# Kernel tuning notes

Measured on AMD Instinct MI355X. Metric: run time of the kernel, lower is better.

The kernel has to match this reference:

```python
import jax, jax.numpy as jnp
from jax import lax
import numpy as np

D_MODEL = 1024
BATCH = 4
SEQ = 4096
DEPTH = 1

N_MEM = 256
EPS = 1e-6
NEG = -1e30
ML_HEADS = 4
ML_DH = 128
ML_WIDTH = ML_HEADS * ML_DH
ML_CHUNK = 64
ML_CONV = 4
NSA_HEADS = 8
NSA_KV = 2
NSA_DH = 64
NSA_WIDTH = NSA_HEADS * NSA_DH
NSA_KV_WIDTH = NSA_KV * NSA_DH
CMP_LEN = 32
CMP_STRIDE = 16
CMP_HIDDEN = 256
SEL_LEN = 64
SEL_TOP = 16
WINDOW = 512
Q_BLOCK = 128
FORCE_BONUS = 1e3
XA_HEADS = 4
XA_DH = 128
XA_WIDTH = XA_HEADS * XA_DH
N_BRANCH = 3
BRANCH_WIDTH = 512
D_FF = 4 * D_MODEL
IN_SPLITS = (ML_WIDTH, ML_WIDTH, ML_WIDTH, ML_WIDTH, ML_HEADS, ML_HEADS,
             NSA_WIDTH, NSA_KV_WIDTH, NSA_KV_WIDTH, NSA_KV_WIDTH, NSA_KV_WIDTH, NSA_KV_WIDTH, NSA_KV_WIDTH,
             3 * NSA_HEADS, XA_WIDTH, N_BRANCH * D_MODEL)
D_IN = 4 * ML_WIDTH + 2 * ML_HEADS + NSA_WIDTH + 6 * NSA_KV_WIDTH + 3 * NSA_HEADS + XA_WIDTH + N_BRANCH * D_MODEL
ML_F_OFF = 4 * ML_WIDTH + ML_HEADS


def rmsnorm(x, g):
    xf = x.astype(jnp.float32)
    y = xf * lax.rsqrt(jnp.mean(xf * xf, axis=-1, keepdims=True) + EPS)
    return (y * g.astype(jnp.float32)).astype(x.dtype)


def alibi_slopes(n):
    return jnp.asarray(2.0 ** (-8.0 * np.arange(1, n + 1) / n), dtype=jnp.float32)


def causal_dwconv(x, w):
    K = w.shape[0]
    T = x.shape[1]
    xp = jnp.pad(x, ((0, 0), (K - 1, 0), (0, 0)))
    y = xp[:, K - 1:K - 1 + T] * w[0]
    for j in range(1, K):
        y = y + xp[:, K - 1 - j:K - 1 - j + T] * w[j]
    return y


def mlstm_chunkwise(q, k, v, i_pre, f_pre):
    f32 = jnp.float32
    B, T, H, Dh = q.shape
    L = ML_CHUNK
    NC = T // L
    def chunks(a):
        return a.astype(f32).reshape(B, NC, L, H, Dh).transpose(0, 3, 1, 2, 4)
    qc, kc, vc = chunks(q), chunks(k) * (Dh ** -0.5), chunks(v)
    li = i_pre.astype(f32).reshape(B, NC, L, H).transpose(0, 3, 1, 2)
    lf = jax.nn.log_sigmoid(f_pre.astype(f32)).reshape(B, NC, L, H).transpose(0, 3, 1, 2)
    b = jnp.cumsum(lf, axis=-1)
    g = b[..., -1]
    causal = np.tril(np.ones((L, L), dtype=bool))
    logD = jnp.where(causal, b[..., :, None] - b[..., None, :] + li[..., None, :], -jnp.inf)
    w_end = g[..., None] - b + li
    m_loc = jnp.max(w_end, axis=-1)
    e = jnp.exp(w_end - m_loc[..., None])
    A = jnp.einsum('bhcs,bhcsk,bhcsv->bhckv', e, kc, vc)
    nA = jnp.einsum('bhcs,bhcsk->bhck', e, kc)

    def step(carry, xs):
        C, n, m = carry
        g_c, m_c, A_c, nA_c = xs
        m_new = jnp.maximum(g_c + m, m_c)
        a = jnp.exp(g_c + m - m_new)
        bb = jnp.exp(m_c - m_new)
        C_new = a[..., None, None] * C + bb[..., None, None] * A_c
        n_new = a[..., None] * n + bb[..., None] * nA_c
        return (C_new, n_new, m_new), (C, n, m)

    init = (jnp.zeros((B, H, Dh, Dh), f32), jnp.zeros((B, H, Dh), f32), jnp.zeros((B, H), f32))
    xs = (jnp.moveaxis(g, 2, 0), jnp.moveaxis(m_loc, 2, 0), jnp.moveaxis(A, 2, 0), jnp.moveaxis(nA, 2, 0))
    _, (C_prev, n_prev, m_prev) = lax.scan(step, init, xs)
    C_prev = jnp.moveaxis(C_prev, 0, 2)
    n_prev = jnp.moveaxis(n_prev, 0, 2)
    m_prev = jnp.moveaxis(m_prev, 0, 2)
    inter_log = b + m_prev[..., None]
    m_t = jnp.maximum(inter_log, jnp.max(logD, axis=-1))
    S = jnp.einsum('bhctd,bhcsd->bhcts', qc, kc) * jnp.exp(logD - m_t[..., None])
    sc = jnp.exp(inter_log - m_t)
    num = jnp.einsum('bhcts,bhcsv->bhctv', S, vc) + sc[..., None] * jnp.einsum('bhctk,bhckv->bhctv', qc, C_prev)
    den = jnp.sum(S, axis=-1) + sc * jnp.einsum('bhctk,bhck->bhct', qc, n_prev)
    h = num / jnp.maximum(jnp.abs(den), jnp.exp(-m_t))[..., None]
    return h.transpose(0, 2, 3, 1, 4).reshape(B, T, H, Dh)


def compress_blocks(kv, pe, w1, w2):
    B, T, G, dh = kv.shape
    nb = (T - CMP_LEN) // CMP_STRIDE + 1
    idx = np.arange(nb)[:, None] * CMP_STRIDE + np.arange(CMP_LEN)[None, :]
    blk = kv[:, idx] + pe[:, None, :]
    blk = blk.transpose(0, 1, 3, 2, 4).reshape(B, nb, G, CMP_LEN * dh)
    return jax.nn.gelu(blk @ w1) @ w2


def nsa_attention(q, kc, vc, ks, vs, kw, vw, gates):
    f32 = jnp.float32
    B, T, H, dh = q.shape
    G = kc.shape[2]
    R = H // G
    nbc = kc.shape[1]
    nbs = T // SEL_LEN
    topn = min(SEL_TOP, nbs)
    scale = dh ** -0.5
    slopes = alibi_slopes(H).reshape(G, R)
    cmp_end = jnp.asarray(np.arange(nbc) * CMP_STRIDE + CMP_LEN - 1, jnp.int32)
    cs = np.arange(nbc) * CMP_STRIDE
    js = np.arange(nbs) * SEL_LEN
    overlap = jnp.asarray(((cs[:, None] < js[None, :] + SEL_LEN) & (cs[:, None] + CMP_LEN > js[None, :])).astype(np.float32))
    qg = q.astype(f32).reshape(B, T, G, R, dh)
    gg = gates.astype(f32).reshape(B, T, G, R, 3)
    kc = kc.astype(f32)
    vc = vc.astype(f32)
    ks_blk = ks.astype(f32).reshape(B, nbs, SEL_LEN, G, dh).transpose(0, 3, 1, 2, 4)
    vs_blk = vs.astype(f32).reshape(B, nbs, SEL_LEN, G, dh).transpose(0, 3, 1, 2, 4)
    kw_pad = jnp.pad(kw.astype(f32), ((0, 0), (WINDOW, 0), (0, 0), (0, 0)))
    vw_pad = jnp.pad(vw.astype(f32), ((0, 0), (WINDOW, 0), (0, 0), (0, 0)))
    b_ix = jnp.arange(B)[:, None, None, None]
    g_ix = jnp.arange(G)[None, None, :, None]
    blk_ids = jnp.arange(nbs)

    def one_block(c):
        t0 = c * Q_BLOCK
        qb = lax.dynamic_slice_in_dim(qg, t0, Q_BLOCK, axis=1) * scale
        gb = lax.dynamic_slice_in_dim(gg, t0, Q_BLOCK, axis=1)
        tpos = t0 + jnp.arange(Q_BLOCK)
        dist_c = tpos[:, None] - cmp_end[None, :]
        s_c = jnp.einsum('bqgrd,bngd->bqgrn', qb, kc) - slopes[:, :, None] * dist_c[:, None, None, :]
        ok_c = (dist_c >= 0)[:, None, None, :]
        p_c = jax.nn.softmax(jnp.where(ok_c, s_c, NEG), axis=-1) * ok_c
        o_c = jnp.einsum('bqgrn,bngd->bqgrd', p_c, vc)
        imp = jnp.einsum('bqgrn,nj->bqgj', p_c, overlap)
        cur = tpos // SEL_LEN
        sel_ok = (blk_ids[None, :] <= cur[:, None])[:, None, :]
        forced = ((blk_ids[None, :] == 0) | (blk_ids[None, :] == cur[:, None]) | (blk_ids[None, :] == cur[:, None] - 1))[:, None, :]
        score = jnp.where(sel_ok, imp + jnp.where(forced, FORCE_BONUS, 0.0), NEG)
        _, idx = lax.top_k(score, topn)
        k_sel = ks_blk[b_ix, g_ix, idx].reshape(B, Q_BLOCK, G, topn * SEL_LEN, dh)
        v_sel = vs_blk[b_ix, g_ix, idx].reshape(B, Q_BLOCK, G, topn * SEL_LEN, dh)
        kpos = (idx[..., None] * SEL_LEN + jnp.arange(SEL_LEN)).reshape(B, Q_BLOCK, G, topn * SEL_LEN)
        dist_s = tpos[None, :, None, None] - kpos
        s_s = jnp.einsum('bqgrd,bqgkd->bqgrk', qb, k_sel) - slopes[None, None, :, :, None] * dist_s[:, :, :, None, :]
        ok_s = (dist_s >= 0)[:, :, :, None, :]
        p_s = jax.nn.softmax(jnp.where(ok_s, s_s, NEG), axis=-1)
        o_s = jnp.einsum('bqgrk,bqgkd->bqgrd', p_s, v_sel)
        k_win = lax.dynamic_slice_in_dim(kw_pad, t0, Q_BLOCK + WINDOW, axis=1)
        v_win = lax.dynamic_slice_in_dim(vw_pad, t0, Q_BLOCK + WINDOW, axis=1)
        wpos = t0 - WINDOW + jnp.arange(Q_BLOCK + WINDOW)
        dist_w = tpos[:, None] - wpos[None, :]
        ok_w = ((dist_w >= 0) & (dist_w < WINDOW) & (wpos[None, :] >= 0))[:, None, None, :]
        s_w = jnp.einsum('bqgrd,bkgd->bqgrk', qb, k_win) - slopes[:, :, None] * dist_w[:, None, None, :]
        p_w = jax.nn.softmax(jnp.where(ok_w, s_w, NEG), axis=-1)
        o_w = jnp.einsum('bqgrk,bkgd->bqgrd', p_w, v_win)
        return gb[..., 0:1] * o_c + gb[..., 1:2] * o_s + gb[..., 2:3] * o_w

    out = lax.map(one_block, jnp.arange(T // Q_BLOCK))
    return jnp.moveaxis(out, 0, 1).reshape(B, T, H * dh)


def memory_cross_attention(q, mem_n, w_mem_kv):
    f32 = jnp.float32
    B, T, _ = q.shape
    M = mem_n.shape[1]
    kv = mem_n @ w_mem_kv
    mk, mv = jnp.split(kv, 2, axis=-1)
    qh = q.astype(f32).reshape(B, T, XA_HEADS, XA_DH) * (XA_DH ** -0.5)
    mk = mk.astype(f32).reshape(B, M, XA_HEADS, XA_DH)
    mv = mv.astype(f32).reshape(B, M, XA_HEADS, XA_DH)
    p = jax.nn.softmax(jnp.einsum('bthd,bmhd->bhtm', qh, mk), axis=-1)
    return jnp.einsum('bhtm,bmhd->bthd', p, mv).reshape(B, T, XA_WIDTH)


def hybrid_layer(h, mem, g_mix, w_in, b_in, ml_conv, ml_norm_g, cmp_pe, cmp_w1, cmp_w2,
                 g_mem, w_mem_kv, w_branch, w_out, g_ffn, w_ff1, w_ff2):
    f32 = jnp.float32
    B, T, _ = h.shape
    dt = h.dtype
    u = rmsnorm(h, g_mix)
    proj = u @ w_in + b_in
    splits = [int(s) for s in np.cumsum(IN_SPLITS)[:-1]]
    (ml_q, ml_k, ml_v, ml_o, ml_i, ml_f, ns_q, ns_kc, ns_vc, ns_ks, ns_vs, ns_kw, ns_vw,
     ns_g, xa_q, mg) = jnp.split(proj, splits, axis=-1)
    qk = jax.nn.silu(causal_dwconv(jnp.concatenate([ml_q, ml_k], axis=-1), ml_conv))
    mq, mk = jnp.split(qk, 2, axis=-1)
    hml = mlstm_chunkwise(mq.reshape(B, T, ML_HEADS, ML_DH), mk.reshape(B, T, ML_HEADS, ML_DH),
                          ml_v.reshape(B, T, ML_HEADS, ML_DH), ml_i, ml_f)
    hml = (hml * lax.rsqrt(jnp.mean(hml * hml, axis=-1, keepdims=True) + EPS)).reshape(B, T, ML_WIDTH)
    y_ml = (jax.nn.sigmoid(ml_o.astype(f32)) * hml * ml_norm_g.astype(f32)).astype(dt)
    kc = compress_blocks(ns_kc.reshape(B, T, NSA_KV, NSA_DH), cmp_pe[0], cmp_w1[0], cmp_w2[0])
    vc = compress_blocks(ns_vc.reshape(B, T, NSA_KV, NSA_DH), cmp_pe[1], cmp_w1[1], cmp_w2[1])
    y_nsa = nsa_attention(ns_q.reshape(B, T, NSA_HEADS, NSA_DH), kc, vc,
                          ns_ks.reshape(B, T, NSA_KV, NSA_DH), ns_vs.reshape(B, T, NSA_KV, NSA_DH),
                          ns_kw.reshape(B, T, NSA_KV, NSA_DH), ns_vw.reshape(B, T, NSA_KV, NSA_DH),
                          jax.nn.sigmoid(ns_g)).astype(dt)
    y_xa = memory_cross_attention(xa_q, rmsnorm(mem, g_mem), w_mem_kv).astype(dt)
    ys = jnp.stack([y_ml, y_nsa, y_xa], axis=2)
    ups = jnp.einsum('btjc,jcd->btjd', ys, w_branch)
    gates = jax.nn.sigmoid(mg.reshape(B, T, N_BRANCH, D_MODEL))
    merged = jnp.sum(gates * ups, axis=2)
    h = h + merged @ w_out
    a = rmsnorm(h, g_ffn) @ w_ff1
    return h + jnp.square(jax.nn.relu(a)) @ w_ff2


def setup_inputs(seed: int = 0) -> dict:
    key = jax.random.key(seed)
# ... rest of the reference not shown
```

## Files before the change

kernel.hip:

```cpp
#include <hip/hip_runtime.h>
#include <hip/hip_cooperative_groups.h>
#include <cstdio>
namespace cg = cooperative_groups;
#include <stdint.h>

typedef unsigned short bf16_t;
__device__ __forceinline__ float bf2f(bf16_t v) { return __uint_as_float(((unsigned)v) << 16); }
__device__ __forceinline__ bf16_t f2bf(float f) { unsigned u = __float_as_uint(f); return (bf16_t)((u + 0x7fffu + ((u >> 16) & 1u)) >> 16); }

constexpr int NB = 4, T = 4096, M = NB * T, D = 1024, DIN = 6944, FF = 4096;
constexpr float EPS = 1e-6f;
constexpr int C_MLI = 2048, C_NSG = 3336, C_MG = 3872;
constexpr int P_MLQ = 0, P_MLK = 512, P_MLV = 1024, P_MLO = 1536, P_NSQ = 2048, P_KC = 2560, P_VC = 2688, P_KS = 2816, P_VS = 2944, P_KW = 3072, P_VW = 3200, P_XAQ = 3328, PW = 3840;
constexpr size_t MiB = 1u << 20;
constexpr size_t WS_U = 40 * MiB;
constexpr size_t WS_P = 72 * MiB;
constexpr size_t WS_Y = 192 * MiB;
constexpr size_t WS_AFFN = 200 * MiB;
constexpr size_t WS_S32 = 240 * MiB;
constexpr size_t WS_MEMN = 242 * MiB;
constexpr size_t WS_MEMKV = 244 * MiB;
constexpr size_t WS_KC = 246 * MiB;
constexpr size_t WS_VC = 246 * MiB + 512 * 1024;
constexpr size_t WS_NA = 247 * MiB;
// ... 264 lines not shown
            PG8_LDB(B1, 1, 1); PG8_STAGE(PG8_SB(1, 0), b3, voffB);
            PG8_BAR; PG8_WAIT_L(0); PG8_MMA(0, 1, At, B1); PG8_BAR;
            PG8_LDA(At, 1, 1); PG8_STAGE(PG8_SA(1, 0), a3, voffA);
            PG8_BAR; PG8_WAIT_L(0); PG8_MMA(1, 0, At, B0); PG8_BAR; PG8_SCHED;
            PG8_STAGE(PG8_SB(1, 1), b3 + hstep, voffB);
            PG8_WAIT_V(6); PG8_BAR; PG8_MMA(1, 1, At, B1); PG8_BAR;
            }
        }
        if constexpr (ALIGN_EPI) { if (wr == 0) PG8_BAR; }
        if constexpr (!Epi::AFTER_DRAIN) { E(acc, cur, wr, wc, fr, fq); S.done(cur); }
        if (!has_next) break;
#pragma unroll
        for (int a = 0; a < 2; ++a)
#pragma unroll
            for (int b = 0; b < 2; ++b)
#pragma unroll
                for (int m = 0; m < 4; ++m)
#pragma unroll
                    for (int n = 0; n < 2; ++n) acc[a][b][m][n] = (f32x4){0.f, 0.f, 0.f, 0.f};
        cur = nxt; cA = nA; cB = nB; ++ui;
        if constexpr (ALIGN_EPI) { if (wr == 1) PG8_BAR; }
    }
    PG8_WAIT_V(0);
    if constexpr (!ALIGN_EPI) { if (wr == 0) PG8_BAR; }
    PG8_BAR;
    if constexpr (Epi::AFTER_DRAIN) { E.fused(acc, cur, wr, wc, fr, fq, lds, wid, lane); S.done(cur); }
#undef PG8_SA
#undef PG8_SB
#undef PG8_STAGE
#undef PG8_LDA
#undef PG8_LDB
#undef PG8_MMA
#undef PG8_WAIT_V
#undef PG8_WAIT_L
#undef PG8_BAR
#undef PG8_SCHED
}
}

namespace nsa {
#define NLAS __attribute__((address_space(3)))
typedef short bf16x8 __attribute__((ext_vector_type(8)));
typedef short s16x4 __attribute__((ext_vector_type(4)));
typedef short v4i16_t __attribute__((ext_vector_type(4)));
typedef float f32x4 __attribute__((ext_vector_type(4)));
typedef unsigned u32x4 __attribute__((ext_vector_type(4)));
typedef unsigned u32x2 __attribute__((ext_vector_type(2)));
typedef unsigned long long u64;
constexpr int RS = 144, TILE_B = 64 * RS;
constexpr float LOG2E = 1.4426950408889634f;
constexpr int L_KB0 = 0, L_VB0 = TILE_B, L_KB1 = 2 * TILE_B, L_VB1 = 3 * TILE_B, L_CK = 4 * TILE_B, L_CV = 8 * TILE_B, L_IMP = 12 * TILE_B, L_MSK = L_IMP + 8192, L_WU = L_MSK + 256, L_END = L_WU + 64;
static_assert(L_END <= 131072, "nsa LDS map");
__device__ __forceinline__ s16x4 vtr(const NLAS char* p) { return __builtin_bit_cast(s16x4, __builtin_amdgcn_ds_read_tr16_b64_v4i16((NLAS v4i16_t*)p)); }
__device__ __forceinline__ f32x4 mfma16(bf16x8 a, bf16x8 b, f32x4 c) { return __builtin_amdgcn_mfma_f32_16x16x32_bf16(a, b, c, 0, 0, 0); }
__device__ __forceinline__ unsigned pkbf(float lo, float hi) { return pg8::cvt_pk_bf16(lo, hi); }
__device__ __forceinline__ void qk_tile(f32x4 (&s)[4], const NLAS char* Kb, const bf16x8 (&qf)[2], int i, int g, float kslope, float bt) {
    bf16x8 a[4][2]; const NLAS char* kp = Kb + i * RS + 16 * g;
#pragma unroll
    for (int kb = 0; kb < 4; ++kb) { a[kb][0] = *(const NLAS bf16x8*)(kp + kb * 16 * RS); a[kb][1] = *(const NLAS bf16x8*)(kp + kb * 16 * RS + 64); }
#pragma unroll
    for (int kb = 0; kb < 4; ++kb) { f32x4 ci; ci[0] = fmaf(kslope, (float)(kb * 16 + 0), bt); ci[1] = fmaf(kslope, (float)(kb * 16 + 1), bt); ci[2] = fmaf(kslope, (float)(kb * 16 + 2), bt); ci[3] = fmaf(kslope, (float)(kb * 16 + 3), bt);
        s[kb] = mfma16(a[kb][0], qf[0], ci); }
#pragma unroll
    for (int kb = 0; kb < 4; ++kb) s[kb] = mfma16(a[kb][1], qf[1], s[kb]);
}
__device__ __forceinline__ void pv_tile(f32x4 (&o)[4], const NLAS char* Vb, const f32x4 (&p)[4], int i, int g) {
    const NLAS char* vb = Vb + (4 * g + (i >> 2)) * RS + (i & 3) * 8;
    s16x4 lo[2][4], hi[2][4];
#pragma unroll
    for (int kk = 0; kk < 2; ++kk)
#pragma unroll
        for (int db = 0; db < 4; ++db) { const NLAS char* vp = vb + (2 * kk) * 16 * RS + db * 32; lo[kk][db] = vtr(vp); hi[kk][db] = vtr(vp + 16 * RS); }
    bf16x8 pf[2];
#pragma unroll
    for (int kk = 0; kk < 2; ++kk) { u32x4 pw; pw.x = pkbf(p[2 * kk][0], p[2 * kk][1]); pw.y = pkbf(p[2 * kk][2], p[2 * kk][3]); pw.z = pkbf(p[2 * kk + 1][0], p[2 * kk + 1][1]); pw.w = pkbf(p[2 * kk + 1][2], p[2 * kk + 1][3]);
        pf[kk] = __builtin_bit_cast(bf16x8, pw); }
#pragma unroll
    for (int kk = 0; kk < 2; ++kk)
#pragma unroll
        for (int db = 0; db < 4; ++db) o[db] = mfma16((bf16x8){lo[kk][db][0], lo[kk][db][1], lo[kk][db][2], lo[kk][db][3], hi[kk][db][0], hi[kk][db][1], hi[kk][db][2], hi[kk][db][3]}, pf[kk], o[db]);
}
constexpr float THR = 6.0f;
template <bool FIRST>
__device__ __forceinline__ void online_tile(f32x4 (&s)[4], float& m, float& l, f32x4 (&o)[4], bool needmask, int base, int lo, int hi) {
    if (needmask) {
#pragma unroll
        for (int kb = 0; kb < 4; ++kb)
#pragma unroll
            for (int r = 0; r < 4; ++r) { const int pos = base + kb * 16 + r; s[kb][r] = (pos >= lo && pos <= hi) ? s[kb][r] : -INFINITY; } }
    float mt = fmaxf(fmaxf(fmaxf(s[0][0], s[0][1]), fmaxf(s[0][2], s[0][3])), fmaxf(fmaxf(s[1][0], s[1][1]), fmaxf(s[1][2], s[1][3])));
    mt = fmaxf(mt, fmaxf(fmaxf(fmaxf(s[2][0], s[2][1]), fmaxf(s[2][2], s[2][3])), fmaxf(fmaxf(s[3][0], s[3][1]), fmaxf(s[3][2], s[3][3]))));
    if (FIRST || __any(mt > THR)) {
        mt = fmaxf(mt, __shfl_xor(mt, 16)); mt = fmaxf(mt, __shfl_xor(mt, 32));
        const float d = FIRST ? mt : fmaxf(mt, 0.f), f = __builtin_amdgcn_exp2f(-d); m += d; l *= f;
#pragma unroll
        for (int db = 0; db < 4; ++db) o[db] = o[db] * f;
#pragma unroll
        for (int kb = 0; kb < 4; ++kb) s[kb] = s[kb] - d; }
    float sum = 0.f;
#pragma unroll
    for (int kb = 0; kb < 4; ++kb)
#pragma unroll
        for (int r = 0; r < 4; ++r) { const float p = __builtin_amdgcn_exp2f(s[kb][r]); s[kb][r] = p; sum += p; }
    l += sum;
}
struct Stg { u32x4 k, v; };
__device__ __forceinline__ void stg_load(Stg& r, const bf16_t* kb, const bf16_t* vb, size_t pitch, int tid) { const size_t off = (size_t)(tid >> 3) * pitch + (tid & 7) * 8; r.k = *(const u32x4*)(kb + off); r.v = *(const u32x4*)(vb + off); }
__device__ __forceinline__ void stg_store(NLAS char* lds, int ko, int vo, const Stg& r, int tid) { const int off = (tid >> 3) * RS + (tid & 7) * 16; *(NLAS u32x4*)(lds + ko + off) = r.k; *(NLAS u32x4*)(lds + vo + off) = r.v; }
__device__ __forceinline__ float sigm(float v) { return __builtin_amdgcn_rcpf(1.f + __expf(-v)); }

__device__ __forceinline__ void unit(NLAS char* lds, const bf16_t* P, const float* S32, const bf16_t* KC, const bf16_t* VC, bf16_t* Ynsa, int b, int gq, int ti) {
    const int tid = threadIdx.x, lane = tid & 63, w = __builtin_amdgcn_readfirstlane(tid >> 6), i = lane & 15, g = lane >> 4;
    const int t0 = ti * 32, tl_mine = i >> 2, r = i & 3, h = gq * 4 + r, t = t0 + 4 * w + tl_mine; const size_t m = (size_t)b * T + t;
    const float slope2 = __builtin_amdgcn_exp2f(-(float)(h + 1)) * LOG2E;
    bf16x8 qf[2]; constexpr float QS = 0.125f * LOG2E;
    { const bf16_t* qp = P + m * PW + P_NSQ + h * 64 + 8 * g;
#pragma unroll
      for (int ks = 0; ks < 2; ++ks) { const u32x4 raw = *(const u32x4*)(qp + 32 * ks); u32x4 sc;
          sc.x = pkbf(pg8::bflo(raw.x) * QS, pg8::bfhi(raw.x) * QS); sc.y = pkbf(pg8::bflo(raw.y) * QS, pg8::bfhi(raw.y) * QS);
          sc.z = pkbf(pg8::bflo(raw.z) * QS, pg8::bfhi(raw.z) * QS); sc.w = pkbf(pg8::bflo(raw.w) * QS, pg8::bfhi(raw.w) * QS);
          qf[ks] = __builtin_bit_cast(bf16x8, sc); } }
    const float* gp = S32 + m * 32 + 8 + h * 3;
    const float gate0 = sigm(gp[0]), gate1 = sigm(gp[1]), gate2 = sigm(gp[2]);
    f32x4 outacc[4];
#pragma unroll
    for (int db = 0; db < 4; ++db) outacc[db] = (f32x4){0.f, 0.f, 0.f, 0.f};
    const int ntc = (ti >> 5) + 1;
    for (int tile = 0; tile < ntc; ++tile) { Stg sr; const size_t row0 = ((size_t)(b * 256 + tile * 64) * 2 + gq) * 64; stg_load(sr, KC + row0, VC + row0, 128, tid); stg_store(lds, L_CK + tile * TILE_B, L_CV + tile * TILE_B, sr, tid); }
    __syncthreads();
    { const int nmax = (t - 31) >> 4; const float kslope = 16.f * slope2, c = -slope2 * (float)(t - 31);
      float mc = -INFINITY, lc = 0.f;
#pragma unroll 1
      for (int tile = 0; tile < ntc; ++tile) { f32x4 s[4]; qk_tile(s, lds + L_CK + tile * TILE_B, qf, i, g, kslope, fmaf(kslope, (float)(tile * 64 + 4 * g), c));
          float mt = -INFINITY;
#pragma unroll
          for (int kb = 0; kb < 4; ++kb)
#pragma unroll
              for (int rr = 0; rr < 4; ++rr) { const int n = tile * 64 + kb * 16 + 4 * g + rr; const float v = (n <= nmax) ? s[kb][rr] : -INFINITY; s[kb][rr] = v; mt = fmaxf(mt, v); }
          mt = fmaxf(mt, __shfl_xor(mt, 16)); mt = fmaxf(mt, __shfl_xor(mt, 32));
          const float mn = fmaxf(mc, mt), ms = (mn == -INFINITY) ? 0.f : mn; float sum = 0.f;
#pragma unroll
          for (int kb = 0; kb < 4; ++kb)
#pragma unroll
              for (int rr = 0; rr < 4; ++rr) sum += __builtin_amdgcn_exp2f(s[kb][rr] - ms);
          lc = lc * __builtin_amdgcn_exp2f(mc - ms) + sum; mc = mn; }
      lc += __shfl_xor(lc, 16); lc += __shfl_xor(lc, 32);
      const float ms = (mc == -INFINITY) ? 0.f : mc, inv = lc > 0.f ? 1.f / lc : 0.f;
      f32x4 oc[4];
#pragma unroll
      for (int db = 0; db < 4; ++db) oc[db] = (f32x4){0.f, 0.f, 0.f, 0.f};
      NLAS float* imp_s = (NLAS float*)(lds + L_IMP) + (w * 4 + tl_mine) * 64;
      float cprev = 0.f;
#pragma unroll 1
      for (int tile = 0; tile < 4; ++tile) {
          if (tile < ntc) { f32x4 s[4]; qk_tile(s, lds + L_CK + tile * TILE_B, qf, i, g, kslope, fmaf(kslope, (float)(tile * 64 + 4 * g), c));
#pragma unroll
              for (int kb = 0; kb < 4; ++kb)
#pragma unroll
                  for (int rr = 0; rr < 4; ++rr) { const int n = tile * 64 + kb * 16 + 4 * g + rr; const float v = (n <= nmax) ? s[kb][rr] : -INFINITY; s[kb][rr] = __builtin_amdgcn_exp2f(v - ms) * inv; }
              pv_tile(oc, lds + L_CV + tile * TILE_B, s, i, g);
#pragma unroll
              for (int kb = 0; kb < 4; ++kb) { const f32x4 pv = s[kb];
                  float a = (pv[0] + pv[1]) + (pv[2] + pv[3]), cc = pv[3];
                  a += __shfl_xor(a, 1); a += __shfl_xor(a, 2); cc += __shfl_xor(cc, 1); cc += __shfl_xor(cc, 2);
                  const float up = __shfl(cc, (lane + 48) & 63);
                  const float im = a + (g > 0 ? up : cprev); cprev = up;
                  if (r == 0) imp_s[4 * (tile * 4 + kb) + g] = im; }
          } else { if (r == 0) {
#pragma unroll
              for (int kb = 0; kb < 4; ++kb) imp_s[4 * (tile * 4 + kb) + g] = 0.f; } }
      }
#pragma unroll
      for (int db = 0; db < 4; ++db) outacc[db] = outacc[db] + oc[db] * gate0;
    }
    __syncthreads();
    NLAS float* impw = (NLAS float*)(lds + L_IMP) + w * 256;
    float myscore[4];
#pragma unroll
    for (int tl = 0; tl < 4; ++tl) { const int tt = t0 + 4 * w + tl, cur = tt >> 6, j = lane; const bool valid = j <= cur, forced = (j == 0) || (j == cur) || (j == cur - 1);
        const float s = valid ? impw[tl * 64 + j] + (forced ? 1000.f : 0.f) : -1e30f; myscore[tl] = s; }
    __syncthreads();
#pragma unroll
    for (int tl = 0; tl < 4; ++tl) impw[tl * 64 + lane] = myscore[tl];
    __syncthreads();
    u64 wmask[4], wun = 0ull;
#pragma unroll
    for (int tl = 0; tl < 4; ++tl) { const int tt = t0 + 4 * w + tl, cur = tt >> 6; const float s = myscore[tl]; int rank = 0;
        for (int jj = 0; jj < 64; ++jj) { const float o = impw[tl * 64 + jj]; rank += (o > s || (o == s && jj < lane)) ? 1 : 0; }
        wmask[tl] = __ballot(rank < 16 && lane <= cur); wun |= wmask[tl]; }
    if (lane == 0) { NLAS u64* mk = (NLAS u64*)(lds + L_MSK) + w * 4; mk[0] = wmask[0]; mk[1] = wmask[1]; mk[2] = wmask[2]; mk[3] = wmask[3]; ((NLAS u64*)(lds + L_WU))[w] = wun; }
    __syncthreads();
    const u64 mymask = ((const NLAS u64*)(lds + L_MSK))[w * 4 + tl_mine];
    u64 uall = 0ull;
#pragma unroll
    for (int ww = 0; ww < 8; ++ww) uall |= ((const NLAS u64*)(lds + L_WU))[ww];
    uall = ((u64)__builtin_amdgcn_readfirstlane((unsigned)(uall >> 32)) << 32) | (u64)__builtin_amdgcn_readfirstlane((unsigned)uall);
    const size_t rowb = (size_t)b * T;
    {
        float ms_ = 0.f, ls = 0.f; f32x4 os[4];
#pragma unroll
        for (int db = 0; db < 4; ++db) os[db] = (f32x4){0.f, 0.f, 0.f, 0.f};
        const bf16_t* kcol = P + rowb * PW + P_KS + gq * 64; const bf16_t* vcol = P + rowb * PW + P_VS + gq * 64;
        const float c = -slope2 * (float)t;
        const int jcur = t0 >> 6;
        const u64 wall = ((const NLAS u64*)(lds + L_MSK))[w * 4 + 0] & ((const NLAS u64*)(lds + L_MSK))[w * 4 + 1] & ((const NLAS u64*)(lds + L_MSK))[w * 4 + 2] & ((const NLAS u64*)(lds + L_MSK))[w * 4 + 3];
        const u64 wallu = ((u64)__builtin_amdgcn_readfirstlane((unsigned)(wall >> 32)) << 32) | (u64)__builtin_amdgcn_readfirstlane((unsigned)wall);
        u64 rem = uall & ((1ull << jcur) - 1ull); int j = jcur; int cur = 0; bool first = true;
        Stg sr; stg_load(sr, kcol + (size_t)j * 64 * PW, vcol + (size_t)j * 64 * PW, PW, tid); stg_store(lds, L_KB0, L_VB0, sr, tid);
        int jn = rem ? 63 - __builtin_clzll(rem) : -1; if (jn >= 0) rem &= ~(1ull << jn);
        if (jn >= 0) stg_load(sr, kcol + (size_t)jn * 64 * PW, vcol + (size_t)jn * 64 * PW, PW, tid);
        __syncthreads();
        for (;;) {
            const int jnn = (jn >= 0 && rem) ? 63 - __builtin_clzll(rem) : -1; if (jnn >= 0) rem &= ~(1ull << jnn);
            if (jn >= 0) stg_store(lds, cur ? L_KB0 : L_KB1, cur ? L_VB0 : L_VB1, sr, tid);
            if (jnn >= 0) stg_load(sr, kcol + (size_t)jnn * 64 * PW, vcol + (size_t)jnn * 64 * PW, PW, tid);
            if ((wun >> j) & 1ull) { f32x4 s[4];
                const float bt = fmaf(slope2, (float)(j * 64 + 4 * g), c) - ms_ + (((mymask >> j) & 1ull) ? 0.f : -1e30f);
                qk_tile(s, lds + (cur ? L_KB1 : L_KB0), qf, i, g, slope2, bt);
                if (first) online_tile<true>(s, ms_, ls, os, true, j * 64 + 4 * g, 0, t); else online_tile<false>(s, ms_, ls, os, false, 0, 0, 0);
                pv_tile(os, lds + (cur ? L_VB1 : L_VB0), s, i, g); }
            first = false;
            __syncthreads();
            if (jn < 0) break;
            j = jn; jn = jnn; cur ^= 1;
        }
        ls += __shfl_xor(ls, 16); ls += __shfl_xor(ls, 32);
        const float sc1 = gate1 / ls;
#pragma unroll
        for (int db = 0; db < 4; ++db) outacc[db] = outacc[db] + os[db] * sc1;
    }
    {
        float mw = 0.f, lw = 0.f; f32x4 ow[4];
#pragma unroll
        for (int db = 0; db < 4; ++db) ow[db] = (f32x4){0.f, 0.f, 0.f, 0.f};
        const bf16_t* kcol = P + rowb * PW + P_KW + gq * 64; const bf16_t* vcol = P + rowb * PW + P_VW + gq * 64;
        const float c = -slope2 * (float)t;
        const int j0 = (t0 - 511) > 0 ? ((t0 - 511) >> 6) : 0, j1 = t0 >> 6, tw0 = t0 + 4 * w;
        int j = j1, cur = 0; bool first = true;
        Stg sr; stg_load(sr, kcol + (size_t)j * 64 * PW, vcol + (size_t)j * 64 * PW, PW, tid); stg_store(lds, L_KB0, L_VB0, sr, tid);
        if (j > j0) stg_load(sr, kcol + (size_t)(j - 1) * 64 * PW, vcol + (size_t)(j - 1) * 64 * PW, PW, tid);
        __syncthreads();
        for (;;) {
            if (j > j0) stg_store(lds, cur ? L_KB0 : L_KB1, cur ? L_VB0 : L_VB1, sr, tid);
            if (j - 1 > j0) stg_load(sr, kcol + (size_t)(j - 2) * 64 * PW, vcol + (size_t)(j - 2) * 64 * PW, PW, tid);
            if (64 * j <= tw0 + 3 && 64 * j + 63 >= tw0 - 511) { f32x4 s[4];
                qk_tile(s, lds + (cur ? L_KB1 : L_KB0), qf, i, g, slope2, fmaf(slope2, (float)(j * 64 + 4 * g), c) - mw);
                const bool needmask = first || (64 * j < tw0 + 3 - 511);
                if (first) online_tile<true>(s, mw, lw, ow, true, j * 64 + 4 * g, t - 511, t); else online_tile<false>(s, mw, lw, ow, needmask, j * 64 + 4 * g, t - 511, t);
                pv_tile(ow, lds + (cur ? L_VB1 : L_VB0), s, i, g); }
            first = false;
            __syncthreads();
            if (j <= j0) break;
            --j; cur ^= 1;
        }
        lw += __shfl_xor(lw, 16); lw += __shfl_xor(lw, 32);
        const float sc2 = gate2 / lw;
#pragma unroll
        for (int db = 0; db < 4; ++db) outacc[db] = outacc[db] + ow[db] * sc2;
    }
    bf16_t* yo = Ynsa + m * 512 + h * 64 + 4 * g;
#pragma unroll
    for (int db = 0; db < 4; ++db) { u32x2 v; v.x = pkbf(outacc[db][0], outacc[db][1]); v.y = pkbf(outacc[db][2], outacc[db][3]); *(u32x2*)(yo + db * 16) = v; }
}
__device__ __forceinline__ void phase(NLAS char* lds, const bf16_t* P, const float* S32, const bf16_t* KC, const bf16_t* VC, bf16_t* Ynsa) {
    const int G = gridDim.x, bid = blockIdx.x;
    if (G == 256) { const int base = bid >> 3, bg = bid & 7;
#pragma unroll 1
        for (int k = 0; k < 4; ++k) { const int ti = (k == 0) ? 127 - base : (k == 1) ? 64 + base : (k == 2) ? 63 - base : base; unit(lds, P, S32, KC, VC, Ynsa, bg >> 1, bg & 1, ti); } }
    else {
#pragma unroll 1
        for (int u = bid; u < 1024; u += G) unit(lds, P, S32, KC, VC, Ynsa, (u & 7) >> 1, u & 1, 127 - (u >> 3)); }
}
}

namespace xa {
using nsa::bf16x8; using nsa::s16x4; using nsa::f32x4; using nsa::u32x4; using nsa::u32x2; using nsa::vtr; using nsa::mfma16; using nsa::pkbf;
constexpr int RS = 272, TILE_B = 64 * RS;
__device__ __forceinline__ int l_k(int tile) { return tile * 2 * TILE_B; }
__device__ __forceinline__ int l_v(int tile) { return tile * 2 * TILE_B + TILE_B; }
__device__ __forceinline__ void unit(NLAS char* lds, const bf16_t* P, const bf16_t* MEMKV, bf16_t* Yxa, int b, int h, int tt) {
    const int tid = threadIdx.x, lane = tid & 63, w = __builtin_amdgcn_readfirstlane(tid >> 6), i = lane & 15, g = lane >> 4;
    const size_t m = (size_t)b * T + tt * 128 + 16 * w + i;
    const bf16_t* kbase = MEMKV + (size_t)b * 256 * 1024 + h * 128;
    { u32x4 st[4][4]; const bf16_t* p0 = kbase + (size_t)(tid >> 3) * 1024 + (tid & 7) * 8;
#pragma unroll
      for (int tile = 0; tile < 4; ++tile) { const bf16_t* p = p0 + (size_t)tile * 64 * 1024; st[tile][0] = *(const u32x4*)p; st[tile][1] = *(const u32x4*)(p + 64); st[tile][2] = *(const u32x4*)(p + 512); st[tile][3] = *(const u32x4*)(p + 576); }
      const int off = (tid >> 3) * RS + (tid & 7) * 16;
#pragma unroll
      for (int tile = 0; tile < 4; ++tile) { *(NLAS u32x4*)(lds + l_k(tile) + off) = st[tile][0]; *(NLAS u32x4*)(lds + l_k(tile) + off + 128) = st[tile][1]; *(NLAS u32x4*)(lds + l_v(tile) + off) = st[tile][2]; *(NLAS u32x4*)(lds + l_v(tile) + off + 128) = st[tile][3]; } }
    bf16x8 qf[4];
    { const bf16_t* qp = P + m * PW + P_XAQ + h * 128 + 8 * g;
#pragma unroll
      for (int ks = 0; ks < 4; ++ks) qf[ks] = *(const bf16x8*)(qp + 32 * ks); }
    const float scale2 = 0.08838834764831845f * nsa::LOG2E;
    float mx = -INFINITY, l = 0.f; f32x4 o[8];
#pragma unroll
    for (int db = 0; db < 8; ++db) o[db] = (f32x4){0.f, 0.f, 0.f, 0.f};
    __syncthreads();
#pragma unroll 1
    for (int tile = 0; tile < 4; ++tile) {
        const NLAS char* Kb = lds + l_k(tile); const NLAS char* Vb = lds + l_v(tile);
        f32x4 s[4];
        { bf16x8 a[4][4];
#pragma unroll
          for (int kb = 0; kb < 4; ++kb)
#pragma unroll
              for (int ks = 0; ks < 4; ++ks) a[kb][ks] = *(const NLAS bf16x8*)(Kb + (kb * 16 + i) * RS + 16 * g + 64 * ks);
#pragma unroll
          for (int kb = 0; kb < 4; ++kb) s[kb] = mfma16(a[kb][0], qf[0], (f32x4){0.f, 0.f, 0.f, 0.f});
#pragma unroll
          for (int ks = 1; ks < 4; ++ks)
#pragma unroll
              for (int kb = 0; kb < 4; ++kb) s[kb] = mfma16(a[kb][ks], qf[ks], s[kb]); }
        float mt = -INFINITY;
#pragma unroll
        for (int kb = 0; kb < 4; ++kb)
#pragma unroll
            for (int r = 0; r < 4; ++r) { const float v = s[kb][r] * scale2; s[kb][r] = v; mt = fmaxf(mt, v); }
        mt = fmaxf(mt, __shfl_xor(mt, 16)); mt = fmaxf(mt, __shfl_xor(mt, 32));
        const float mn = fmaxf(mx, mt), alpha = __builtin_amdgcn_exp2f(mx - mn); float sum = 0.f;
#pragma unroll
        for (int kb = 0; kb < 4; ++kb)
#pragma unroll
            for (int r = 0; r < 4; ++r) { const float p = __builtin_amdgcn_exp2f(s[kb][r] - mn); s[kb][r] = p; sum += p; }
        l = l * alpha + sum; mx = mn;
#pragma unroll
        for (int db = 0; db < 8; ++db) o[db] = o[db] * alpha;
        const NLAS char* vb = Vb + (4 * g + (i >> 2)) * RS + (i & 3) * 8;
#pragma unroll
        for (int kk = 0; kk < 2; ++kk) {
            u32x4 pw; pw.x = pkbf(s[2 * kk][0], s[2 * kk][1]); pw.y = pkbf(s[2 * kk][2], s[2 * kk][3]); pw.z = pkbf(s[2 * kk + 1][0], s[2 * kk + 1][1]); pw.w = pkbf(s[2 * kk + 1][2], s[2 * kk + 1][3]);
            const bf16x8 pf = __builtin_bit_cast(bf16x8, pw);
            s16x4 lo[8], hi[8];
#pragma unroll
            for (int db = 0; db < 8; ++db) { const NLAS char* vp = vb + (2 * kk) * 16 * RS + db * 32; lo[db] = vtr(vp); hi[db] = vtr(vp + 16 * RS); }
#pragma unroll
// ... 459 lines not shown
```

Before: 1.043 ms.

## Process KV tiles in pairs per barrier and fuse compressed-branch passes

The selected and sliding-window attention loops now stage and process two 64-key tiles per iteration, reusing the compressed-branch LDS slots as extra buffers, so barriers and load latency are amortised over twice the work. The compressed branch turns its two passes (a max/sum pass, then a probability pass) into one online-softmax pass. Importance sums are kept in registers and normalised at the end. Several block-wide barriers around the importance scores become per-wave LDS waits. The cost is more registers and a more complex, fragile pipeline; the barrier removal depends on each wave touching only its own LDS region.

```diff
diff --git a/kernel.hip b/kernel.hip
--- a/kernel.hip
+++ b/kernel.hip
@@ -370,7 +370,8 @@
 }
 constexpr float THR = 6.0f;
 template <bool FIRST>
-__device__ __forceinline__ void online_tile(f32x4 (&s)[4], float& m, float& l, f32x4 (&o)[4], bool needmask, int base, int lo, int hi) {
+__device__ __forceinline__ float online_tile(f32x4 (&s)[4], float& m, float& l, f32x4 (&o)[4], bool needmask, int base, int lo, int hi) {
+    float fret = 1.f;
     if (needmask) {
 #pragma unroll
         for (int kb = 0; kb < 4; ++kb)
@@ -380,7 +381,7 @@
     mt = fmaxf(mt, fmaxf(fmaxf(fmaxf(s[2][0], s[2][1]), fmaxf(s[2][2], s[2][3])), fmaxf(fmaxf(s[3][0], s[3][1]), fmaxf(s[3][2], s[3][3]))));
     if (FIRST || __any(mt > THR)) {
         mt = fmaxf(mt, __shfl_xor(mt, 16)); mt = fmaxf(mt, __shfl_xor(mt, 32));
-        const float d = FIRST ? mt : fmaxf(mt, 0.f), f = __builtin_amdgcn_exp2f(-d); m += d; l *= f;
+        const float d = FIRST ? ((mt == -INFINITY) ? 0.f : mt) : fmaxf(mt, 0.f), f = __builtin_amdgcn_exp2f(-d); m += d; l *= f; fret = f;
 #pragma unroll
         for (int db = 0; db < 4; ++db) o[db] = o[db] * f;
 #pragma unroll
@@ -391,10 +392,24 @@
 #pragma unroll
         for (int r = 0; r < 4; ++r) { const float p = __builtin_amdgcn_exp2f(s[kb][r]); s[kb][r] = p; sum += p; }
     l += sum;
+    return fret;
 }
 struct Stg { u32x4 k, v; };
 __device__ __forceinline__ void stg_load(Stg& r, const bf16_t* kb, const bf16_t* vb, size_t pitch, int tid) { const size_t off = (size_t)(tid >> 3) * pitch + (tid & 7) * 8; r.k = *(const u32x4*)(kb + off); r.v = *(const u32x4*)(vb + off); }
 __device__ __forceinline__ void stg_store(NLAS char* lds, int ko, int vo, const Stg& r, int tid) { const int off = (tid >> 3) * RS + (tid & 7) * 16; *(NLAS u32x4*)(lds + ko + off) = r.k; *(NLAS u32x4*)(lds + vo + off) = r.v; }
+template <bool FIRST>
+__device__ __forceinline__ void pair_tiles(const NLAS char* lds, int koA, int voA, int koB, int voB, bool na, bool nb, const bf16x8 (&qf)[2], int i, int g, float slope2,
+                                           float btA, float btB, bool maskA, bool maskB, int baseA, int baseB, int lo, int hi, float& m, float& l, f32x4 (&o)[4]) {
+    f32x4 sa[4], sb[4];
+    if (na) qk_tile(sa, lds + koA, qf, i, g, slope2, btA - m);
+    if (nb) qk_tile(sb, lds + koB, qf, i, g, slope2, btB - m);
+    float da = 0.f;
+    if (na) { const float m0 = m; online_tile<FIRST>(sa, m, l, o, FIRST || maskA, baseA, lo, hi); da = m - m0; pv_tile(o, lds + voA, sa, i, g); }
+    if (nb) { if (__any(da != 0.f)) {
+#pragma unroll
+            for (int kb = 0; kb < 4; ++kb) sb[kb] = sb[kb] - da; }
+        online_tile<false>(sb, m, l, o, maskB, baseB, lo, hi); pv_tile(o, lds + voB, sb, i, g); }
+}
 __device__ __forceinline__ float sigm(float v) { return __builtin_amdgcn_rcpf(1.f + __expf(-v)); }
 
 __device__ __forceinline__ void unit(NLAS char* lds, const bf16_t* P, const float* S32, const bf16_t* KC, const bf16_t* VC, bf16_t* Ynsa, int b, int gq, int ti) {
@@ -414,63 +429,54 @@
 #pragma unroll
     for (int db = 0; db < 4; ++db) outacc[db] = (f32x4){0.f, 0.f, 0.f, 0.f};
     const int ntc = (ti >> 5) + 1;
-    for (int tile = 0; tile < ntc; ++tile) { Stg sr; const size_t row0 = ((size_t)(b * 256 + tile * 64) * 2 + gq) * 64; stg_load(sr, KC + row0, VC + row0, 128, tid); stg_store(lds, L_CK + tile * TILE_B, L_CV + tile * TILE_B, sr, tid); }
-    __syncthreads();
-    { const int nmax = (t - 31) >> 4; const float kslope = 16.f * slope2, c = -slope2 * (float)(t - 31);
-      float mc = -INFINITY, lc = 0.f;
-#pragma unroll 1
-      for (int tile = 0; tile < ntc; ++tile) { f32x4 s[4]; qk_tile(s, lds + L_CK + tile * TILE_B, qf, i, g, kslope, fmaf(kslope, (float)(tile * 64 + 4 * g), c));
-          float mt = -INFINITY;
-#pragma unroll
-          for (int kb = 0; kb < 4; ++kb)
-#pragma unroll
-              for (int rr = 0; rr < 4; ++rr) { const int n = tile * 64 + kb * 16 + 4 * g + rr; const float v = (n <= nmax) ? s[kb][rr] : -INFINITY; s[kb][rr] = v; mt = fmaxf(mt, v); }
-          mt = fmaxf(mt, __shfl_xor(mt, 16)); mt = fmaxf(mt, __shfl_xor(mt, 32));
-          const float mn = fmaxf(mc, mt), ms = (mn == -INFINITY) ? 0.f : mn; float sum = 0.f;
-#pragma unroll
-          for (int kb = 0; kb < 4; ++kb)
-#pragma unroll
-              for (int rr = 0; rr < 4; ++rr) sum += __builtin_amdgcn_exp2f(s[kb][rr] - ms);
-          lc = lc * __builtin_amdgcn_exp2f(mc - ms) + sum; mc = mn; }
-      lc += __shfl_xor(lc, 16); lc += __shfl_xor(lc, 32);
-      const float ms = (mc == -INFINITY) ? 0.f : mc, inv = lc > 0.f ? 1.f / lc : 0.f;
-      f32x4 oc[4];
+    { Stg sc_[4];
+#pragma unroll
+      for (int tile = 0; tile < 4; ++tile) if (tile < ntc) { const size_t row0 = ((size_t)(b * 256 + tile * 64) * 2 + gq) * 64; stg_load(sc_[tile], KC + row0, VC + row0, 128, tid); }
+#pragma unroll
+      for (int tile = 0; tile < 4; ++tile) if (tile < ntc) stg_store(lds, L_CK + tile * TILE_B, L_CV + tile * TILE_B, sc_[tile], tid); }
+    __syncthreads();
+    { const int nmax = (t - 31) >> 4, nmax_w = ((t0 + 4 * w) - 31) >> 4; const float kslope = 16.f * slope2, c = -slope2 * (float)(t - 31);
+      float mc = 0.f, lc = 0.f; f32x4 oc[4]; float av[16], cv[16];
 #pragma unroll
       for (int db = 0; db < 4; ++db) oc[db] = (f32x4){0.f, 0.f, 0.f, 0.f};
-      NLAS float* imp_s = (NLAS float*)(lds + L_IMP) + (w * 4 + tl_mine) * 64;
-      float cprev = 0.f;
-#pragma unroll 1
-      for (int tile = 0; tile < 4; ++tile) {
-          if (tile < ntc) { f32x4 s[4]; qk_tile(s, lds + L_CK + tile * TILE_B, qf, i, g, kslope, fmaf(kslope, (float)(tile * 64 + 4 * g), c));
-#pragma unroll
-              for (int kb = 0; kb < 4; ++kb)
-#pragma unroll
-                  for (int rr = 0; rr < 4; ++rr) { const int n = tile * 64 + kb * 16 + 4 * g + rr; const float v = (n <= nmax) ? s[kb][rr] : -INFINITY; s[kb][rr] = __builtin_amdgcn_exp2f(v - ms) * inv; }
+#pragma unroll
+      for (int q = 0; q < 16; ++q) { av[q] = 0.f; cv[q] = 0.f; }
+      bool firstc = true;
+#pragma unroll
+      for (int tile = 3; tile >= 0; --tile) {
+          if (tile < ntc) { f32x4 s[4]; qk_tile(s, lds + L_CK + tile * TILE_B, qf, i, g, kslope, fmaf(kslope, (float)(tile * 64 + 4 * g), c) - mc);
+              const bool needmask = (tile * 64 + 63 > nmax_w);
+              const float f = firstc ? online_tile<true>(s, mc, lc, oc, needmask, tile * 64 + 4 * g, -0x40000000, nmax) : online_tile<false>(s, mc, lc, oc, needmask, tile * 64 + 4 * g, -0x40000000, nmax);
+              if (!firstc && __any(f != 1.f)) {
+#pragma unroll
+                  for (int q = 0; q < 16; ++q) { av[q] *= f; cv[q] *= f; } }
+              firstc = false;
               pv_tile(oc, lds + L_CV + tile * TILE_B, s, i, g);
 #pragma unroll
               for (int kb = 0; kb < 4; ++kb) { const f32x4 pv = s[kb];
                   float a = (pv[0] + pv[1]) + (pv[2] + pv[3]), cc = pv[3];
                   a += __shfl_xor(a, 1); a += __shfl_xor(a, 2); cc += __shfl_xor(cc, 1); cc += __shfl_xor(cc, 2);
-                  const float up = __shfl(cc, (lane + 48) & 63);
-                  const float im = a + (g > 0 ? up : cprev); cprev = up;
-                  if (r == 0) imp_s[4 * (tile * 4 + kb) + g] = im; }
-          } else { if (r == 0) {
-#pragma unroll
-              for (int kb = 0; kb < 4; ++kb) imp_s[4 * (tile * 4 + kb) + g] = 0.f; } }
+                  av[tile * 4 + kb] = a; cv[tile * 4 + kb] = cc; } }
       }
-#pragma unroll
-      for (int db = 0; db < 4; ++db) outacc[db] = outacc[db] + oc[db] * gate0;
-    }
-    __syncthreads();
+      lc += __shfl_xor(lc, 16); lc += __shfl_xor(lc, 32);
+      const float inv = lc > 0.f ? 1.f / lc : 0.f, g0i = gate0 * inv;
+#pragma unroll
+      for (int db = 0; db < 4; ++db) outacc[db] = outacc[db] + oc[db] * g0i;
+      NLAS float* imp_s = (NLAS float*)(lds + L_IMP) + (w * 4 + tl_mine) * 64;
+      float cprev = 0.f;
+#pragma unroll
+      for (int q = 0; q < 16; ++q) { const float up = __shfl(cv[q], (lane + 48) & 63); const float im = (av[q] + (g > 0 ? up : cprev)) * inv; cprev = up; if (r == 0) imp_s[4 * q + g] = im; }
+    }
     NLAS float* impw = (NLAS float*)(lds + L_IMP) + w * 256;
     float myscore[4];
+    asm volatile("s_waitcnt lgkmcnt(0)" ::: "memory");
 #pragma unroll
     for (int tl = 0; tl < 4; ++tl) { const int tt = t0 + 4 * w + tl, cur = tt >> 6, j = lane; const bool valid = j <= cur, forced = (j == 0) || (j == cur) || (j == cur - 1);
         const float s = valid ? impw[tl * 64 + j] + (forced ? 1000.f : 0.f) : -1e30f; myscore[tl] = s; }
-    __syncthreads();
+    asm volatile("s_waitcnt lgkmcnt(0)" ::: "memory");
 #pragma unroll
     for (int tl = 0; tl < 4; ++tl) impw[tl * 64 + lane] = myscore[tl];
-    __syncthreads();
+    asm volatile("s_waitcnt lgkmcnt(0)" ::: "memory");
     u64 wmask[4], wun = 0ull;
 #pragma unroll
     for (int tl = 0; tl < 4; ++tl) { const int tt = t0 + 4 * w + tl, cur = tt >> 6; const float s = myscore[tl]; int rank = 0;
@@ -491,26 +497,35 @@
         const bf16_t* kcol = P + rowb * PW + P_KS + gq * 64; const bf16_t* vcol = P + rowb * PW + P_VS + gq * 64;
         const float c = -slope2 * (float)t;
         const int jcur = t0 >> 6;
-        const u64 wall = ((const NLAS u64*)(lds + L_MSK))[w * 4 + 0] & ((const NLAS u64*)(lds + L_MSK))[w * 4 + 1] & ((const NLAS u64*)(lds + L_MSK))[w * 4 + 2] & ((const NLAS u64*)(lds + L_MSK))[w * 4 + 3];
-        const u64 wallu = ((u64)__builtin_amdgcn_readfirstlane((unsigned)(wall >> 32)) << 32) | (u64)__builtin_amdgcn_readfirstlane((unsigned)wall);
-        u64 rem = uall & ((1ull << jcur) - 1ull); int j = jcur; int cur = 0; bool first = true;
-        Stg sr; stg_load(sr, kcol + (size_t)j * 64 * PW, vcol + (size_t)j * 64 * PW, PW, tid); stg_store(lds, L_KB0, L_VB0, sr, tid);
-        int jn = rem ? 63 - __builtin_clzll(rem) : -1; if (jn >= 0) rem &= ~(1ull << jn);
-        if (jn >= 0) stg_load(sr, kcol + (size_t)jn * 64 * PW, vcol + (size_t)jn * 64 * PW, PW, tid);
+        u64 rem = uall & ((1ull << jcur) - 1ull);
+#define NSA_NEXT(dst) { dst = rem ? 63 - __builtin_clzll(rem) : -1; if (dst >= 0) rem &= ~(1ull << dst); }
+#define NSA_KO(p, h) ((p) ? L_CK + (h) * TILE_B : ((h) ? L_KB1 : L_KB0))
+#define NSA_VO(p, h) ((p) ? L_CV + (h) * TILE_B : ((h) ? L_VB1 : L_VB0))
+        int ja = jcur, jb, na_, nb_, cur = 0; bool first = true;
+        NSA_NEXT(jb)
+        Stg sr0, sr1;
+        stg_load(sr0, kcol + (size_t)ja * 64 * PW, vcol + (size_t)ja * 64 * PW, PW, tid); stg_store(lds, L_KB0, L_VB0, sr0, tid);
+        if (jb >= 0) { stg_load(sr1, kcol + (size_t)jb * 64 * PW, vcol + (size_t)jb * 64 * PW, PW, tid); stg_store(lds, L_KB1, L_VB1, sr1, tid); }
+        NSA_NEXT(na_) NSA_NEXT(nb_)
+        if (na_ >= 0) stg_load(sr0, kcol + (size_t)na_ * 64 * PW, vcol + (size_t)na_ * 64 * PW, PW, tid);
+        if (nb_ >= 0) stg_load(sr1, kcol + (size_t)nb_ * 64 * PW, vcol + (size_t)nb_ * 64 * PW, PW, tid);
         __syncthreads();
         for (;;) {
-            const int jnn = (jn >= 0 && rem) ? 63 - __builtin_clzll(rem) : -1; if (jnn >= 0) rem &= ~(1ull << jnn);
-            if (jn >= 0) stg_store(lds, cur ? L_KB0 : L_KB1, cur ? L_VB0 : L_VB1, sr, tid);
-            if (jnn >= 0) stg_load(sr, kcol + (size_t)jnn * 64 * PW, vcol + (size_t)jnn * 64 * PW, PW, tid);
-            if ((wun >> j) & 1ull) { f32x4 s[4];
-                const float bt = fmaf(slope2, (float)(j * 64 + 4 * g), c) - ms_ + (((mymask >> j) & 1ull) ? 0.f : -1e30f);
-                qk_tile(s, lds + (cur ? L_KB1 : L_KB0), qf, i, g, slope2, bt);
-                if (first) online_tile<true>(s, ms_, ls, os, true, j * 64 + 4 * g, 0, t); else online_tile<false>(s, ms_, ls, os, false, 0, 0, 0);
-                pv_tile(os, lds + (cur ? L_VB1 : L_VB0), s, i, g); }
+            if (na_ >= 0) stg_store(lds, NSA_KO(cur ^ 1, 0), NSA_VO(cur ^ 1, 0), sr0, tid);
+            if (nb_ >= 0) stg_store(lds, NSA_KO(cur ^ 1, 1), NSA_VO(cur ^ 1, 1), sr1, tid);
+            int nna, nnb; NSA_NEXT(nna) NSA_NEXT(nnb)
+            if (nna >= 0) stg_load(sr0, kcol + (size_t)nna * 64 * PW, vcol + (size_t)nna * 64 * PW, PW, tid);
+            if (nnb >= 0) stg_load(sr1, kcol + (size_t)nnb * 64 * PW, vcol + (size_t)nnb * 64 * PW, PW, tid);
+            const bool na = (wun >> ja) & 1ull, nb = (jb >= 0) && ((wun >> jb) & 1ull);
+            if (na || nb) {
+                const float btA = fmaf(slope2, (float)(ja * 64 + 4 * g), c) + (((mymask >> ja) & 1ull) ? 0.f : -1e30f);
+                const float btB = fmaf(slope2, (float)((jb < 0 ? 0 : jb) * 64 + 4 * g), c) + ((jb >= 0 && ((mymask >> jb) & 1ull)) ? 0.f : -1e30f);
+                if (first) pair_tiles<true>(lds, NSA_KO(cur, 0), NSA_VO(cur, 0), NSA_KO(cur, 1), NSA_VO(cur, 1), na, nb, qf, i, g, slope2, btA, btB, true, false, ja * 64 + 4 * g, 0, 0, t, ms_, ls, os);
+                else pair_tiles<false>(lds, NSA_KO(cur, 0), NSA_VO(cur, 0), NSA_KO(cur, 1), NSA_VO(cur, 1), na, nb, qf, i, g, slope2, btA, btB, false, false, 0, 0, 0, t, ms_, ls, os); }
             first = false;
             __syncthreads();
-            if (jn < 0) break;
-            j = jn; jn = jnn; cur ^= 1;
+            if (na_ < 0) break;
+            ja = na_; jb = nb_; na_ = nna; nb_ = nnb; cur ^= 1;
         }
         ls += __shfl_xor(ls, 16); ls += __shfl_xor(ls, 32);
         const float sc1 = gate1 / ls;
@@ -524,22 +539,29 @@
         const bf16_t* kcol = P + rowb * PW + P_KW + gq * 64; const bf16_t* vcol = P + rowb * PW + P_VW + gq * 64;
         const float c = -slope2 * (float)t;
         const int j0 = (t0 - 511) > 0 ? ((t0 - 511) >> 6) : 0, j1 = t0 >> 6, tw0 = t0 + 4 * w;
-        int j = j1, cur = 0; bool first = true;
-        Stg sr; stg_load(sr, kcol + (size_t)j * 64 * PW, vcol + (size_t)j * 64 * PW, PW, tid); stg_store(lds, L_KB0, L_VB0, sr, tid);
-        if (j > j0) stg_load(sr, kcol + (size_t)(j - 1) * 64 * PW, vcol + (size_t)(j - 1) * 64 * PW, PW, tid);
+        int ja = j1, cur = 0; bool first = true;
+        Stg sr0, sr1;
+        stg_load(sr0, kcol + (size_t)ja * 64 * PW, vcol + (size_t)ja * 64 * PW, PW, tid); stg_store(lds, L_KB0, L_VB0, sr0, tid);
+        if (ja - 1 >= j0) { stg_load(sr1, kcol + (size_t)(ja - 1) * 64 * PW, vcol + (size_t)(ja - 1) * 64 * PW, PW, tid); stg_store(lds, L_KB1, L_VB1, sr1, tid); }
+        if (ja - 2 >= j0) stg_load(sr0, kcol + (size_t)(ja - 2) * 64 * PW, vcol + (size_t)(ja - 2) * 64 * PW, PW, tid);
+        if (ja - 3 >= j0) stg_load(sr1, kcol + (size_t)(ja - 3) * 64 * PW, vcol + (size_t)(ja - 3) * 64 * PW, PW, tid);
         __syncthreads();
         for (;;) {
-            if (j > j0) stg_store(lds, cur ? L_KB0 : L_KB1, cur ? L_VB0 : L_VB1, sr, tid);
-            if (j - 1 > j0) stg_load(sr, kcol + (size_t)(j - 2) * 64 * PW, vcol + (size_t)(j - 2) * 64 * PW, PW, tid);
-            if (64 * j <= tw0 + 3 && 64 * j + 63 >= tw0 - 511) { f32x4 s[4];
-                qk_tile(s, lds + (cur ? L_KB1 : L_KB0), qf, i, g, slope2, fmaf(slope2, (float)(j * 64 + 4 * g), c) - mw);
-                const bool needmask = first || (64 * j < tw0 + 3 - 511);
-                if (first) online_tile<true>(s, mw, lw, ow, true, j * 64 + 4 * g, t - 511, t); else online_tile<false>(s, mw, lw, ow, needmask, j * 64 + 4 * g, t - 511, t);
-                pv_tile(ow, lds + (cur ? L_VB1 : L_VB0), s, i, g); }
+            if (ja - 2 >= j0) stg_store(lds, NSA_KO(cur ^ 1, 0), NSA_VO(cur ^ 1, 0), sr0, tid);
+            if (ja - 3 >= j0) stg_store(lds, NSA_KO(cur ^ 1, 1), NSA_VO(cur ^ 1, 1), sr1, tid);
+            if (ja - 4 >= j0) stg_load(sr0, kcol + (size_t)(ja - 4) * 64 * PW, vcol + (size_t)(ja - 4) * 64 * PW, PW, tid);
+            if (ja - 5 >= j0) stg_load(sr1, kcol + (size_t)(ja - 5) * 64 * PW, vcol + (size_t)(ja - 5) * 64 * PW, PW, tid);
+            const int jb = ja - 1;
+            const bool na = (64 * ja <= tw0 + 3) && (64 * ja + 63 >= tw0 - 511), nb = (jb >= j0) && (64 * jb <= tw0 + 3) && (64 * jb + 63 >= tw0 - 511);
+            if (na || nb) {
+                const float btA = fmaf(slope2, (float)(ja * 64 + 4 * g), c), btB = fmaf(slope2, (float)(jb * 64 + 4 * g), c);
+                const bool maskA = (64 * ja < tw0 + 3 - 511), maskB = (64 * jb < tw0 + 3 - 511);
+                if (first) pair_tiles<true>(lds, NSA_KO(cur, 0), NSA_VO(cur, 0), NSA_KO(cur, 1), NSA_VO(cur, 1), na, nb, qf, i, g, slope2, btA, btB, true, maskB, ja * 64 + 4 * g, jb * 64 + 4 * g, t - 511, t, mw, lw, ow);
+                else pair_tiles<false>(lds, NSA_KO(cur, 0), NSA_VO(cur, 0), NSA_KO(cur, 1), NSA_VO(cur, 1), na, nb, qf, i, g, slope2, btA, btB, maskA, maskB, ja * 64 + 4 * g, jb * 64 + 4 * g, t - 511, t, mw, lw, ow); }
             first = false;
             __syncthreads();
-            if (j <= j0) break;
-            --j; cur ^= 1;
+            if (ja - 2 < j0) break;
+            ja -= 2; cur ^= 1;
         }
         lw += __shfl_xor(lw, 16); lw += __shfl_xor(lw, 32);
         const float sc2 = gate2 / lw;
```

New measurement: 1.036 ms. Within noise of the previous version (-0.7%).
